# Kernel optimization log

Measured on AMD Instinct MI355X. Metric: run time of the kernel, lower is better.

The kernel has to match this reference:

```python
"""Hybrid interleaved decoder trunk: 4 post-norm (DeepNorm) residual layers.

Layer i uses token mixer (i mod 2): even layers run a causal multi-scale pooling mixer,
odd layers run a causal LongNet-style dilated sliding-window attention. In every layer
the active mixer shares ONE combined input projection and ONE output projection with a
4-head cross-attention into 256 fixed memory tokens (concatenated head groups). Every
layer then applies a PEER product-key expert-retrieval channel mixer.

Inputs:  x   (BATCH, SEQ, D_MODEL) float32
         mem (BATCH, 256, D_MODEL) float32
         per-layer weights (see setup_inputs)
Output:  (BATCH, SEQ, D_MODEL)
"""
import jax, jax.numpy as jnp
from jax import lax

D_MODEL = 2048
BATCH = 8
SEQ = 4096
DEPTH = 4

N_MEM = 256
HEAD_DIM = 128
MIX_WIDTH = D_MODEL
MEM_HEADS = 4
MEM_WIDTH = MEM_HEADS * HEAD_DIM
LOCAL_WIDTH = MIX_WIDTH - MEM_WIDTH
POOL_WINDOWS = (2, 4, 8, 16)
POOL_GROUP = LOCAL_WIDTH // len(POOL_WINDOWS)
DIL_PATTERNS = ((128, 1), (512, 4), (2048, 16))
DIL_HEADS_PER_GROUP = LOCAL_WIDTH // HEAD_DIM // len(DIL_PATTERNS)
DIL_GROUP_WIDTH = DIL_HEADS_PER_GROUP * HEAD_DIM
Q_BLOCK = 128
N_MIXERS = 2
N_POOL_LAYERS = (DEPTH + 1) // 2
N_DIL_LAYERS = DEPTH // 2
PEER_HEADS = 8
PEER_N_KEYS = 128
PEER_EXPERTS = PEER_N_KEYS * PEER_N_KEYS
PEER_TOPK = 16
PEER_QDIM = 256
PEER_HALF = PEER_QDIM // 2
PEER_CHUNK = 128
DEEPNORM_ALPHA = (2 * DEPTH) ** 0.25
DEEPNORM_BETA = (8 * DEPTH) ** -0.25
LN_EPS = 1e-5
NEG = -1e30


def layer_norm(z, g, b):
    zf = z.astype(jnp.float32)
    mu = jnp.mean(zf, axis=-1, keepdims=True)
    var = jnp.mean(jnp.square(zf - mu), axis=-1, keepdims=True)
    return ((zf - mu) * lax.rsqrt(var + LN_EPS) * g.astype(jnp.float32)
            + b.astype(jnp.float32)).astype(z.dtype)


def pool_mixer(p, w_pool, s_pool):
    """p: (B,S,LOCAL_WIDTH). Per channel group: trailing mean over window w (cumsum form,
    count excludes padding) minus the token, per-group linear map, per-channel scale."""
    B, S, _ = p.shape
    pf = p.astype(jnp.float32)
    csum = jnp.cumsum(pf, axis=1)
    t = jnp.arange(S)
    outs = []
    for g, w in enumerate(POOL_WINDOWS):
        sl = slice(g * POOL_GROUP, (g + 1) * POOL_GROUP)
        cg = csum[..., sl]
        lower = jnp.pad(cg[:, :S - w], ((0, 0), (w, 0), (0, 0)))
        cnt = jnp.minimum(t + 1, w).astype(jnp.float32)[None, :, None]
        diff = ((cg - lower) / cnt - pf[..., sl]).astype(p.dtype)
        outs.append(diff @ w_pool[g])
    return jnp.concatenate(outs, axis=-1) * s_pool


def dilated_attention(q, k, v):
    """q,k,v: (B,S,LOCAL_WIDTH), 3 head groups x 4 heads. Causal dilated windows with
    keys gathered by stride; group outputs weighted by normalised softmax denominators."""
    B, S, _ = q.shape
    nb = S // Q_BLOCK
    starts = jnp.arange(nb) * Q_BLOCK
    scale = HEAD_DIM ** -0.5
    outs, lses = [], []
    for g, (window, dil) in enumerate(DIL_PATTERNS):
        sl = slice(g * DIL_GROUP_WIDTH, (g + 1) * DIL_GROUP_WIDTH)
        qg = q[..., sl].reshape(B, S, DIL_HEADS_PER_GROUP, HEAD_DIM)
        kg = k[..., sl].reshape(B, S, DIL_HEADS_PER_GROUP, HEAD_DIM)
        vg = v[..., sl].reshape(B, S, DIL_HEADS_PER_GROUP, HEAD_DIM)
        offs = dil * jnp.arange(window // dil + 1)

        def block(start, qg=qg, kg=kg, vg=vg, offs=offs):
            t = start + jnp.arange(Q_BLOCK)
            idx = t[:, None] - offs[None, :]
            valid = idx >= 0
            idx = jnp.maximum(idx, 0)
            qb = lax.dynamic_slice_in_dim(qg, start, Q_BLOCK, axis=1)
            kb = jnp.take(kg, idx, axis=1)
            vb = jnp.take(vg, idx, axis=1)
            s = jnp.einsum('bqhd,bqjhd->bhqj', qb, kb).astype(jnp.float32) * scale
            s = jnp.where(valid[None, None], s, NEG)
            lse = jax.nn.logsumexp(s, axis=-1)
            pr = jnp.exp(s - lse[..., None]).astype(vb.dtype)
            o = jnp.einsum('bhqj,bqjhd->bqhd', pr, vb)
            return o, lse

        o, lse = lax.map(block, starts)
        outs.append(o.transpose(1, 0, 2, 3, 4).reshape(B, S, DIL_HEADS_PER_GROUP, HEAD_DIM))
        lses.append(lse.transpose(1, 0, 3, 2).reshape(B, S, DIL_HEADS_PER_GROUP))
    alpha = jax.nn.softmax(jnp.stack(lses, axis=0), axis=0)
    merged = [outs[g] * alpha[g][..., None].astype(outs[g].dtype) for g in range(len(DIL_PATTERNS))]
    return jnp.concatenate(merged, axis=2).reshape(B, S, LOCAL_WIDTH)


def memory_attention(qm, mem, w_kv):
    """qm: (B,S,MEM_WIDTH); mem: (B,N_MEM,D). Full softmax over memory tokens."""
    B, S, _ = qm.shape
    kv = mem @ w_kv
    km = kv[..., :MEM_WIDTH].reshape(B, -1, MEM_HEADS, HEAD_DIM)
    vm = kv[..., MEM_WIDTH:].reshape(B, -1, MEM_HEADS, HEAD_DIM)
    qh = qm.reshape(B, S, MEM_HEADS, HEAD_DIM)
    s = jnp.einsum('bshd,bmhd->bhsm', qh, km).astype(jnp.float32) * (HEAD_DIM ** -0.5)
    pr = jax.nn.softmax(s, axis=-1).astype(vm.dtype)
    return jnp.einsum('bhsm,bmhd->bshd', pr, vm).reshape(B, S, MEM_WIDTH)


def peer_ffn(x, w_q, sub_keys, u, v):
    """PEER: 8 product-key heads retrieve top-16 of 16384 single-neuron experts each."""
    B, S, D = x.shape
    xt = x.reshape(-1, PEER_CHUNK, D)

    def chunk(xc):
        q = (xc @ w_q).reshape(PEER_CHUNK, PEER_HEADS, 2, PEER_HALF)
        s = jnp.einsum('chpk,hpnk->chpn', q, sub_keys).astype(jnp.float32)
        v1, i1 = lax.top_k(s[:, :, 0], PEER_TOPK)
        v2, i2 = lax.top_k(s[:, :, 1], PEER_TOPK)
        cand = (v1[..., :, None] + v2[..., None, :]).reshape(PEER_CHUNK, PEER_HEADS, PEER_TOPK * PEER_TOPK)
        cidx = (i1[..., :, None] * PEER_N_KEYS + i2[..., None, :]).reshape(PEER_CHUNK, PEER_HEADS, PEER_TOPK * PEER_TOPK)
        sv, sel = lax.top_k(cand, PEER_TOPK)
        eidx = jnp.take_along_axis(cidx, sel, axis=-1)
        gate = jax.nn.softmax(sv, axis=-1)
        u_sel = u[eidx]
        a = jnp.einsum('cd,chkd->chk', xc, u_sel).astype(jnp.float32)
        wgt = (gate * jax.nn.gelu(a, approximate=False)).astype(xc.dtype)
        v_sel = v[eidx]
        return jnp.einsum('chk,chkd->cd', wgt, v_sel)

    return lax.map(chunk, xt).reshape(B, S, D)


def setup_inputs(seed: int = 0) -> dict:
    key = jax.random.key(seed)
    ks = jax.random.split(key, 18)

    def nrm(k, shape, scale):
        return jax.random.normal(k, shape, jnp.float32) * scale

    s_in = D_MODEL ** -0.5
    beta = DEEPNORM_BETA
    x = nrm(ks[0], (BATCH, SEQ, D_MODEL), 1.0)
    mem = nrm(ks[1], (BATCH, N_MEM, D_MODEL), 1.0)
    w_in_a = jnp.concatenate([nrm(ks[2], (N_POOL_LAYERS, D_MODEL, LOCAL_WIDTH), s_in * beta),
                              nrm(ks[3], (N_POOL_LAYERS, D_MODEL, MEM_WIDTH), s_in)], axis=-1)
    w_pool = nrm(ks[4], (N_POOL_LAYERS, len(POOL_WINDOWS), POOL_GROUP, POOL_GROUP), POOL_GROUP ** -0.5)
    s_pool = 1.0 + nrm(ks[5], (N_POOL_LAYERS, LOCAL_WIDTH), 0.1)
    w_in_b = jnp.concatenate([nrm(ks[6], (N_DIL_LAYERS, D_MODEL, 2 * LOCAL_WIDTH), s_in),
                              nrm(ks[7], (N_DIL_LAYERS, D_MODEL, LOCAL_WIDTH), s_in * beta),
                              nrm(ks[8], (N_DIL_LAYERS, D_MODEL, MEM_WIDTH), s_in)], axis=-1)
    w_mem_kv = jnp.concatenate([nrm(ks[9], (DEPTH, D_MODEL, MEM_WIDTH), s_in),
                                nrm(ks[10], (DEPTH, D_MODEL, MEM_WIDTH), s_in * beta)], axis=-1)
    w_o = nrm(ks[11], (DEPTH, MIX_WIDTH, D_MODEL), MIX_WIDTH ** -0.5 * beta)
    ln_g = 1.0 + nrm(ks[12], (DEPTH, 2, D_MODEL), 0.05)
    ln_b = nrm(ks[13], (DEPTH, 2, D_MODEL), 0.02)
    peer_wq = nrm(ks[14], (DEPTH, D_MODEL, PEER_HEADS * PEER_QDIM), s_in)
    peer_keys = nrm(ks[15], (DEPTH, PEER_HEADS, 2, PEER_N_KEYS, PEER_HALF), PEER_HALF ** -0.5)
    peer_u = nrm(ks[16], (DEPTH, PEER_EXPERTS, D_MODEL), s_in)
    peer_v = nrm(ks[17], (DEPTH, PEER_EXPERTS, D_MODEL), beta * PEER_HEADS ** -0.5)
    return {"x": x, "mem": mem, "w_in_a": w_in_a, "w_pool": w_pool, "s_pool": s_pool,
            "w_in_b": w_in_b, "w_mem_kv": w_mem_kv, "w_o": w_o, "ln_g": ln_g, "ln_b": ln_b,
            "peer_wq": peer_wq, "peer_keys": peer_keys, "peer_u": peer_u, "peer_v": peer_v}


def reference(x, mem, w_in_a, w_pool, s_pool, w_in_b, w_mem_kv, w_o, ln_g, ln_b,
              peer_wq, peer_keys, peer_u, peer_v):
    ia = 0
    ib = 0
    for i in range(DEPTH):
        if i % N_MIXERS == 0:
            h = x @ w_in_a[ia]
            local = pool_mixer(h[..., :LOCAL_WIDTH], w_pool[ia], s_pool[ia])
            qm = h[..., LOCAL_WIDTH:]
            ia += 1
        else:
            h = x @ w_in_b[ib]
            q = h[..., :LOCAL_WIDTH]
            k = h[..., LOCAL_WIDTH:2 * LOCAL_WIDTH]
            v = h[..., 2 * LOCAL_WIDTH:3 * LOCAL_WIDTH]
            local = dilated_attention(q, k, v)
            qm = h[..., 3 * LOCAL_WIDTH:]
            ib += 1
        mem_out = memory_attention(qm, mem, w_mem_kv[i])
        mix = jnp.concatenate([local, mem_out], axis=-1) @ w_o[i]
        x = layer_norm(DEEPNORM_ALPHA * x + mix, ln_g[i, 0], ln_b[i, 0])
        ffn = peer_ffn(x, peer_wq[i], peer_keys[i], peer_u[i], peer_v[i])
        x = layer_norm(DEEPNORM_ALPHA * x + ffn, ln_g[i, 1], ln_b[i, 1])
    return x
```

## Files before the change

kernel.hip:

```cpp
#include <hip/hip_runtime.h>
#include <stdint.h>
#define PG8_ALIGN_DEFAULT true
#define PG8_SP2_DEFAULT true
namespace pg8 {
#define PG8_LAS __attribute__((address_space(3)))
typedef unsigned short bf16_t;
typedef short bf16x8 __attribute__((ext_vector_type(8)));
typedef float f32x4 __attribute__((ext_vector_type(4)));
typedef unsigned u32x4 __attribute__((ext_vector_type(4)));
constexpr int BM = 256, BK = 64, HALF = 128, HTB = HALF * BK * 2  , STAGE_BYTES = 8 * HTB, NXCD = 8, WGM = 8;

__host__ __device__ __forceinline__ int lds_byte(int r, int c) { const int st = (r >> 4) * 2 + (c >> 5), rr = r & 15, cc = c & 31, ob = rr * 64 + cc * 2; return st * 1024 + (ob ^ (((ob >> 9) & 1) << 5)); }
__host__ __device__ __forceinline__ void stage_rc(int b, int& R, int& C) { const int st = b / 1024, sb = b % 1024, swz = sb ^ (((sb >> 9) & 1) << 5); R = (st >> 1) * 16 + swz / 64; C = (st & 1) * 32 + (swz % 64) / 2; }
__host__ __device__ __forceinline__ int perm32(int rho) { const int n = rho >> 4, i = rho & 15; return 8 * (i >> 2) + 4 * n + (i & 3); }

struct Unit { int pm, pn; };
struct Gemm { const bf16_t* A; const bf16_t* Bt; int M, N, K, bdil; };

struct StaticOrder {
    int nM, nN, nwg, G, c;
    __host__ __device__ void init(int M, int N, int G_, int c_) { nM = M / BM; nN = N / BM; nwg = nM * nN; G = G_; c = c_; }
    __host__ __device__ bool next(int i, Unit& u) const {
        const long L = (long)i * G + c; if (L >= nwg) return false;
        int wgid = (int)L; { const int q = nwg / NXCD, r = nwg % NXCD, xcd = wgid % NXCD, off = wgid / NXCD; wgid = (xcd < r ? xcd * (q + 1) : r * (q + 1) + (xcd - r) * q) + off; }
// ... 656 lines not shown
        for (int it = 0; it < 24 && amax <= 3.5f * sc; ++it) { sc *= 0.5f; }
        sb = __float_as_uint(sc) >> 16;
    } else sb = pk_bf16(amax * (1.0f / 6.0f), 0.f) & 0xffffu;
    const float s2 = __uint_as_float(sb << 16);
    const float inv = s2 > 0.f ? 1.0f / s2 : 0.f;
    unsigned q[4];
#pragma unroll
    for (int d = 0; d < 4; ++d) { unsigned r = 0u;
        r = __builtin_amdgcn_cvt_scalef32_pk_fp4_f32(r, clamp6(v[2 * d].x * inv), clamp6(v[2 * d].y * inv), 1.0f, 0);
        r = __builtin_amdgcn_cvt_scalef32_pk_fp4_f32(r, clamp6(v[2 * d].z * inv), clamp6(v[2 * d].w * inv), 1.0f, 1);
        r = __builtin_amdgcn_cvt_scalef32_pk_fp4_f32(r, clamp6(v[2 * d + 1].x * inv), clamp6(v[2 * d + 1].y * inv), 1.0f, 2);
        r = __builtin_amdgcn_cvt_scalef32_pk_fp4_f32(r, clamp6(v[2 * d + 1].z * inv), clamp6(v[2 * d + 1].w * inv), 1.0f, 3);
        q[d] = r; }
    uint4 o; o.x = q[0]; o.y = q[1]; o.z = q[2]; o.w = q[3];
    *(uint4*)(dst + (size_t)row * ROWB + lane * 16) = o;
    *(unsigned short*)(dst + (size_t)row * ROWB + 1024 + lane * 2) = (unsigned short)sb;
}
template <bool GROUPED>
__device__ __forceinline__ void quant_phase(const float* src, unsigned char* dst, int nrows) {
    const int tid = otid(), bid = obid(); const int lane = tid & 63; const int wave = bid * NWAVE + (tid >> 6), nw = gridDim.x * NWAVE;
    for (int row = wave; row < nrows; row += 3 * nw) {
        float4 va[8], vb[8], vc[8];
        const int r1 = row + nw, r2 = row + 2 * nw;
#pragma unroll
        for (int c = 0; c < 8; ++c) va[c] = *(const float4*)(src + (size_t)row * DM + c * 256 + lane * 4);
        if (r1 < nrows) {
#pragma unroll
            for (int c = 0; c < 8; ++c) vb[c] = *(const float4*)(src + (size_t)r1 * DM + c * 256 + lane * 4); }
        if (r2 < nrows) {
#pragma unroll
            for (int c = 0; c < 8; ++c) vc[c] = *(const float4*)(src + (size_t)r2 * DM + c * 256 + lane * 4); }
        __builtin_amdgcn_sched_barrier(0);
        quant_row<GROUPED>(va, dst, row, lane);
        if (r1 < nrows) quant_row<GROUPED>(vb, dst, r1, lane);
        if (r2 < nrows) quant_row<GROUPED>(vc, dst, r2, lane);
    }
}

__device__ __forceinline__ void transpose_wave(const float* src, int lds_, bf16_t* dst, int ldd, int k0, int n0, LAS float* tile, int lane) {
    float4 v[8];
#pragma unroll
    for (int it = 0; it < 8; ++it) v[it] = *(const float4*)(src + (size_t)(k0 + it * 8 + (lane >> 3)) * lds_ + n0 + (lane & 7) * 4);
#pragma unroll
    for (int it = 0; it < 8; ++it) { LAS float* t = tile + (it * 8 + (lane >> 3)) * 33 + (lane & 7) * 4; t[0] = v[it].x; t[1] = v[it].y; t[2] = v[it].z; t[3] = v[it].w; }
    __builtin_amdgcn_fence(__ATOMIC_RELEASE, "wavefront"); __builtin_amdgcn_wave_barrier(); __builtin_amdgcn_fence(__ATOMIC_ACQUIRE, "wavefront");
#pragma unroll
    for (int it = 0; it < 4; ++it) { const int n = it * 8 + (lane >> 3), kc = (lane & 7) * 8; float f[8];
#pragma unroll
        for (int j = 0; j < 8; ++j) f[j] = tile[(kc + j) * 33 + n];
        uint4 o; o.x = pk_bf16(f[0], f[1]); o.y = pk_bf16(f[2], f[3]); o.z = pk_bf16(f[4], f[5]); o.w = pk_bf16(f[6], f[7]);
        *(uint4*)(dst + (size_t)(n0 + n) * ldd + k0 + kc) = o; }
    __builtin_amdgcn_fence(__ATOMIC_RELEASE, "wavefront"); __builtin_amdgcn_wave_barrier(); __builtin_amdgcn_fence(__ATOMIC_ACQUIRE, "wavefront");
}
__device__ __forceinline__ void prologue_phase(const Params& p, LAS unsigned char* lds) {
    const size_t WSQ = (size_t)DM * DM;
    cvt_x_phase(p.x, p.xq, p.xres, (size_t)NT * DM / 4);
    cvt_phase(p.mem, p.membf, (size_t)NB_ * NMEM * DM / 8);
    LAS float* sm = (LAS float*)lds;
    const int bid = obid();
    {
        const int tidw = otid(); const int lanew = tidw & 63, wvw = tidw >> 6;
        LAS float* wt = sm + wvw * (64 * 33);
        for (int it = bid * NWAVE + wvw; it < 23552; it += gridDim.x * NWAVE) {
            if (it < 10240) { const int ib = it / 5120, r = it % 5120, nt = r % 160, kt = r / 160;
                const int n0 = nt * 32, drow = n0 < 3072 ? n0 : (n0 < 4608 ? n0 + 512 : n0 - 1536);
                transpose_wave(p.w_in_b + (size_t)ib * DM * 5120 + n0, 5120, (ib == 0 ? p.wt_in1 : p.wt_in3) + (size_t)drow * DM, DM, kt * 64, 0, wt, lanew); }
            else if (it < 11264) { const int j = it - 10240, ia = j / 512, r = j % 512, nt = r % 16, kt = r / 16;
                transpose_wave(p.w_in_a + (size_t)ia * WSQ + LOCALW, DM, (ia == 0 ? p.wt_in0 : p.wt_in2) + (size_t)LOCALW * DM, DM, kt * 64, nt * 32, wt, lanew); }
            else if (it < 15360) { const int j = it - 11264, l = j / 1024, r = j % 1024, nt = r % 32, kt = r / 32;
                const int n0 = nt * 32; bf16_t* dst = (n0 < 512 ? p.wt_k : p.wt_v) + (size_t)(l * 512 + (n0 & 511)) * DM;
                transpose_wave(p.w_mem_kv + (size_t)l * DM * 1024 + n0, 1024, dst, DM, kt * 64, 0, wt, lanew); }
            else { const int j = it - 15360, l = j / 2048, r = j % 2048, nt = r % 64, kt = r / 64;
                transpose_wave(p.w_o + (size_t)l * WSQ, DM, p.wt_o + (size_t)l * WSQ, DM, kt * 64, nt * 32, wt, lanew); }
        }
        __syncthreads();
    }
    fold_stream(p, lds);
}

__device__ __forceinline__ void pool_add(float (&s)[8], const uint4 v, float sg) {
    s[0] += sg * bf_lo(v.x); s[1] += sg * bf_hi(v.x); s[2] += sg * bf_lo(v.y); s[3] += sg * bf_hi(v.y); s[4] += sg * bf_lo(v.z); s[5] += sg * bf_hi(v.z); s[6] += sg * bf_lo(v.w); s[7] += sg * bf_hi(v.w);
}
__device__ __forceinline__ void pool_phase(const bf16_t* h, unsigned char* mixq) {
    const int tid = otid(), bid = obid();
    for (int item = bid * NTHR + tid; item < NB_ * 64 * 192; item += gridDim.x * NTHR) {
        const int c = (item % 192) * 8, run = (item / 192) & 63, b = item / (192 * 64);
        const int w = 2 << (c / 384), t0 = run * 64;
        const bf16_t* base = h + (size_t)b * SEQ * DM + c;
        float s[8];
#pragma unroll
        for (int j = 0; j < 8; ++j) s[j] = 0.f;
        {
            uint4 wv[16];
#pragma unroll
            for (int i = 1; i <= 16; ++i) { const int t = t0 - i; wv[i - 1] = (i <= w && t >= 0) ? *(const uint4*)(base + (size_t)t * DM) : make_uint4(0u, 0u, 0u, 0u); }
#pragma unroll
            for (int i = 0; i < 16; ++i) pool_add(s, wv[i], 1.0f);
        }
#pragma unroll 1
        for (int tb = 0; tb < 64; tb += 8) {
            uint4 cu[8], ol[8];
#pragma unroll
            for (int j = 0; j < 8; ++j) { const int t = t0 + tb + j; cu[j] = *(const uint4*)(base + (size_t)t * DM);
                ol[j] = (t - w >= 0) ? *(const uint4*)(base + (size_t)(t - w) * DM) : make_uint4(0u, 0u, 0u, 0u); }
#pragma unroll
            for (int j = 0; j < 8; ++j) { const int t = t0 + tb + j;
                pool_add(s, cu[j], 1.0f); pool_add(s, ol[j], -1.0f);
                const float inv = 1.0f / (float)((t + 1) < w ? (t + 1) : w);
                uint2 o;
                o.x = pk4_e4m3(s[0] * inv - bf_lo(cu[j].x), s[1] * inv - bf_hi(cu[j].x), s[2] * inv - bf_lo(cu[j].y), s[3] * inv - bf_hi(cu[j].y));
                o.y = pk4_e4m3(s[4] * inv - bf_lo(cu[j].z), s[5] * inv - bf_hi(cu[j].z), s[6] * inv - bf_lo(cu[j].w), s[7] * inv - bf_hi(cu[j].w));
                *(uint2*)(mixq + ((size_t)b * SEQ + t) * DM + c) = o; }
        }
    }
}

// ... 106 lines not shown
        constexpr int VN = NTL <= 4 ? 2 : 1;
        rawv raw[VN][8];
#define ATT_VT(T) (vtptr + (size_t)(((T) >= t_lo ? (T) : t_lo)) * 16384)
#pragma unroll
        for (int t = 0; t < VN; ++t) if (t < NTL) tile_ld_vt(raw[t], ATT_VT(t), vs, lane);
        __builtin_amdgcn_sched_barrier(0);
#pragma unroll
        for (int t = 0; t < NTL; ++t) {
            tile_st_vt(raw[t % VN], wb, lane);
            ATT_WSYNC();
            __builtin_amdgcn_sched_barrier(0);
            if (t + VN < NTL) tile_ld_vt(raw[t % VN], ATT_VT(t + VN), vs, lane);
            __builtin_amdgcn_sched_barrier(0);
#pragma unroll
            for (int s = 0; s < 2; ++s) { const bf16x8 pf = __builtin_bit_cast(bf16x8, P[t][s]);
                bf16x8 vf[4];
#pragma unroll
                for (int dt = 0; dt < 4; ++dt) vf[dt] = *(const LAS bf16x8*)(wb + (dt * 32 + c) * VPITCH + s * 32 + hf * 16);
#pragma unroll
                for (int dt = 0; dt < 4; ++dt) o[dt] = __builtin_amdgcn_mfma_f32_32x32x16_bf16(vf[dt], pf, o[dt], 0, 0, 0); }
            ATT_WSYNC();
            __builtin_amdgcn_sched_barrier(0);
        }
#undef ATT_VT
    }
}
__device__ __forceinline__ void attn_load_q(bf16x8 (&qf)[8], const bf16_t* q, size_t qs, int lane, LAS unsigned char* wb) {
    rawv raw[8]; tile_ld_rows(raw, q, qs, lane);
    tile_st_rows(raw, wb, lane);
    ATT_WSYNC();
#pragma unroll
    for (int s = 0; s < 8; ++s) qf[s] = *(const LAS bf16x8*)(wb + (lane & 31) * KPITCH + s * 32 + (lane >> 5) * 16);
    ATT_WSYNC();
}
__device__ __forceinline__ float attn_store(const f32x16 (&o)[4], float m, float l, bf16_t* outp, size_t os, int lane, LAS unsigned char* wb) {
    const int c = lane & 31, hf = lane >> 5;
    const float lt = l + __shfl_xor(l, 32), inv = 1.0f / lt;
    typedef unsigned lu2s __attribute__((ext_vector_type(2)));
#pragma unroll
    for (int dt = 0; dt < 4; ++dt)
#pragma unroll
        for (int i = 0; i < 4; ++i) {
            lu2s w; w[0] = pk_bf16(o[dt][4 * i + 0] * inv, o[dt][4 * i + 1] * inv); w[1] = pk_bf16(o[dt][4 * i + 2] * inv, o[dt][4 * i + 3] * inv);
            *(LAS lu2s*)(wb + c * KPITCH + (dt * 32 + 8 * i + 4 * hf) * 2) = w;
        }
    ATT_WSYNC();
#pragma unroll
    for (int i = 0; i < 8; ++i) { const int r = 4 * i + (lane >> 4); const rawv v = *(const LAS rawv*)(wb + r * KPITCH + (lane & 15) * 16);
        *(rawv*)((char*)outp + (size_t)r * os * 2 + (lane & 15) * 16) = v; }
    ATT_WSYNC();
    return m + __builtin_amdgcn_logf(lt);
}

__device__ __forceinline__ void attn_store_q(const f32x16 (&o)[4], float l, unsigned char* outp, size_t os, int lane, LAS unsigned char* ws) {
    const int c = lane & 31, hf = lane >> 5;
    const float lt = l + __shfl_xor(l, 32), inv = 1.0f / lt;
#pragma unroll
    for (int ps = 0; ps < 2; ++ps) {
        if ((c >> 4) == ps) {
#pragma unroll
            for (int dt = 0; dt < 4; ++dt)
#pragma unroll
                for (int i = 0; i < 4; ++i)
                    *(LAS unsigned*)(ws + (c & 15) * 144 + dt * 32 + 8 * i + 4 * hf) = pk4_e4m3(o[dt][4 * i + 0] * inv, o[dt][4 * i + 1] * inv, o[dt][4 * i + 2] * inv, o[dt][4 * i + 3] * inv);
        }
        ATT_WSYNC();
#pragma unroll
        for (int u = 0; u < 2; ++u) { const int r = u * 8 + (lane >> 3); const rawv v = *(const LAS rawv*)(ws + r * 144 + (lane & 7) * 16);
            *(rawv*)(outp + (size_t)(ps * 16 + r) * os + (lane & 7) * 16) = v; }
        ATT_WSYNC();
    }
}
constexpr int MVPITCH = 528, MEMK_OFF = 6144, MEMV_OFF = MEMK_OFF + 256 * KPITCH, MEM_LDS_END = MEMV_OFF + 128 * MVPITCH;
__device__ __forceinline__ void memattn_fill(const bf16_t* kmat, const bf16_t* vtm, int layer, int b, int hh, LAS unsigned char* lds, int tid) {
    const bf16_t* kp = kmat + (size_t)(b * NMEM) * KVLD + layer * 512 + hh * HD;
    const bf16_t* vp = vtm + (size_t)(layer * 512 + hh * HD) * KVLD + b * NMEM;
    rawv rk[8], rv[8];
#pragma unroll
    for (int i = 0; i < 8; ++i) { const int pc = tid + i * NTHR; rk[i] = *(const rawv*)(kp + (size_t)(pc >> 4) * KVLD + (pc & 15) * 8); }
#pragma unroll
    for (int i = 0; i < 8; ++i) { const int pc = tid + i * NTHR; rv[i] = *(const rawv*)(vp + (size_t)(pc >> 5) * KVLD + (pc & 31) * 8); }
#pragma unroll
    for (int i = 0; i < 8; ++i) { const int pc = tid + i * NTHR; *(LAS rawv*)(lds + MEMK_OFF + (pc >> 4) * KPITCH + (pc & 15) * 16) = rk[i]; }
#pragma unroll
    for (int i = 0; i < 8; ++i) { const int pc = tid + i * NTHR; *(LAS rawv*)(lds + MEMV_OFF + (pc >> 5) * MVPITCH + (pc & 31) * 16) = rv[i]; }
}
template <bool FIRST>
__device__ __forceinline__ void memattn_chunk(const bf16x8 (&qf)[8], int T0, float& m, float& l, f32x16 (&o)[4], int lane, LAS unsigned char* lds) {
    const int c = lane & 31, hf = lane >> 5;
    const int krow = (c & 0x13) | ((c & 4) << 1) | ((c & 8) >> 1);
    f32x16 S[4];
#pragma unroll
    for (int t = 0; t < 4; ++t) {
#pragma unroll
        for (int v = 0; v < 16; ++v) S[t][v] = 0.f;
#pragma unroll
        for (int s4 = 0; s4 < 8; s4 += 4) {
            bf16x8 kf[4];
#pragma unroll
            for (int s = 0; s < 4; ++s) kf[s] = *(const LAS bf16x8*)(lds + MEMK_OFF + ((T0 + t) * 32 + krow) * KPITCH + (s4 + s) * 32 + hf * 16);
#pragma unroll
            for (int s = 0; s < 4; ++s) S[t] = __builtin_amdgcn_mfma_f32_32x32x16_bf16(kf[s], qf[s4 + s], S[t], 0, 0, 0);
        }
    }
    float mx = -__builtin_inff();
#pragma unroll
// ... 8 lines not shown
#pragma unroll
            for (int v = 0; v < 16; ++v) o[dt][v] = 0.f;
    } else { const float corr = __builtin_amdgcn_exp2f(m - mn); l *= corr;
#pragma unroll
        for (int dt = 0; dt < 4; ++dt)
#pragma unroll
            for (int v = 0; v < 16; ++v) o[dt][v] *= corr; }
    m = mn;
    float ps = 0.f;
#pragma unroll
    for (int t = 0; t < 4; ++t) {
        float p[16];
#pragma unroll
        for (int v = 0; v < 16; ++v) { p[v] = __builtin_amdgcn_exp2f(S[t][v] - mn); ps += p[v]; }
#pragma unroll
        for (int s = 0; s < 2; ++s) {
            typedef unsigned u32x4v __attribute__((ext_vector_type(4)));
            u32x4v pw; pw.x = pk_bf16(p[8 * s + 0], p[8 * s + 1]); pw.y = pk_bf16(p[8 * s + 2], p[8 * s + 3]); pw.z = pk_bf16(p[8 * s + 4], p[8 * s + 5]); pw.w = pk_bf16(p[8 * s + 6], p[8 * s + 7]);
            const bf16x8 pf = __builtin_bit_cast(bf16x8, pw);
            bf16x8 vf[4];
#pragma unroll
            for (int dt = 0; dt < 4; ++dt) vf[dt] = *(const LAS bf16x8*)(lds + MEMV_OFF + (dt * 32 + c) * MVPITCH + ((T0 + t) * 32 + s * 16 + hf * 8) * 2);
#pragma unroll
            for (int dt = 0; dt < 4; ++dt) o[dt] = __builtin_amdgcn_mfma_f32_32x32x16_bf16(vf[dt], pf, o[dt], 0, 0, 0);
        }
    }
    l += ps;
}
__device__ __forceinline__ void memattn_task(const bf16_t* h, int ldh, int qoff, int tok0, int hh, unsigned char* mixq, int lane, LAS unsigned char* lds, LAS unsigned char* ws) {
    bf16x8 qf[8];
    {
        const char* qb = (const char*)(h + (size_t)tok0 * ldh + qoff + hh * HD);
        rawv raw[8];
#pragma unroll
        for (int i = 0; i < 8; ++i) raw[i] = *(const rawv*)(qb + (size_t)(4 * i + (lane >> 4)) * ldh * 2 + (lane & 15) * 16);
        const int c = lane & 31, hf = lane >> 5;
#pragma unroll
        for (int s = 0; s < 8; ++s) qf[s] = (bf16x8){0, 0, 0, 0, 0, 0, 0, 0};
#pragma unroll
        for (int ps = 0; ps < 4; ++ps) {
            *(LAS rawv*)(ws + (lane >> 4) * KPITCH + (lane & 15) * 16) = raw[2 * ps]; *(LAS rawv*)(ws + (4 + (lane >> 4)) * KPITCH + (lane & 15) * 16) = raw[2 * ps + 1];
            ATT_WSYNC();
#pragma unroll
            for (int s = 0; s < 8; ++s) { const bf16x8 t = *(const LAS bf16x8*)(ws + (c & 7) * KPITCH + s * 32 + hf * 16); if ((c >> 3) == ps) qf[s] = t; }
            ATT_WSYNC();
        }
    }
    float m = -__builtin_inff(), l = 0.f; f32x16 o[4];
    memattn_chunk<true>(qf, 0, m, l, o, lane, lds);
    memattn_chunk<false>(qf, 4, m, l, o, lane, lds);
    attn_store_q(o, l, mixq + (size_t)tok0 * DM + LOCALW + hh * HD, (size_t)DM, lane, ws);
}

template <bool DIL>
__device__ __forceinline__ void attn_phase(const bf16_t* h, int ldh, int qoff, const bf16_t* vtd, const bf16_t* kmat, const bf16_t* vtm, int layer, bf16_t* mix, unsigned char* mixq, LAS unsigned char* lds) {
    const int tid = otid(), bid = obid(); const int lane0 = tid & 63, wv = tid >> 6;
    LAS float* lseb = (LAS float*)lds;
    LAS unsigned char* wb = lds + 6144 + wv * WBUF;
    for (int bt = bid; bt < 256; bt += gridDim.x) {
        const int pi = (bt & 7) * 4 + (bt >> 6), c8 = (bt >> 3) & 7, b = pi >> 2, hh = pi & 3;
        const int tokb = b * SEQ + c8 * 512;
        if (DIL) {
            for (int wt = wv; wt < 48; wt += NWAVE) {
                int lane = lane0; asm volatile("" : "+v"(lane));
                const int g = wt >> 4, idx = wt & 15;
                const int dil = g == 0 ? 1 : (g == 1 ? 4 : 16), Lg = SEQ / dil;
                const int r = g == 0 ? 0 : (g == 1 ? (idx >> 2) : idx), tile = g == 0 ? idx : (g == 1 ? (idx & 3) : 0);
                const int i0 = c8 * (512 / dil) + tile * 32;
                const size_t rs = (size_t)dil * ldh;
                const bf16_t* base = h + (size_t)(b * SEQ + r) * ldh + g * 512 + hh * HD;
                bf16x8 qf[8]; attn_load_q(qf, base + (size_t)i0 * rs, rs, lane, wb);
                const bf16_t* kp = base + LOCALW + (long long)(i0 - 128) * (long long)rs;
                const bf16_t* vp = vtd + (size_t)g * 512 * NT + ((long long)(b * SEQ + r * Lg + i0 - 128) / 32) * 16384 + hh * HD * 32;
                int t_lo = (128 - i0) / 32; t_lo = t_lo < 0 ? 0 : t_lo;
                float m = -__builtin_inff(), l = 0.f; f32x16 o[4];
                attn_chunk<5, true>(qf, kp, rs, vp, (size_t)32, t_lo, true, true, m, l, o, lane, wb);
                const int tl = r + dil * (tile * 32);
                const float lse = attn_store(o, m, l, mix + (size_t)(tokb + tl) * DM + g * 512 + hh * HD, (size_t)dil * DM, lane, wb);
                if (lane < 32) lseb[g * 512 + tl + dil * lane] = lse;
            }
        }
        {
            int tz = tid; asm volatile("" : "+v"(tz));
            __syncthreads();
            memattn_fill(kmat, vtm, layer, b, hh, lds, tz);
            __syncthreads();
            for (int wt = wv; wt < 16; wt += NWAVE) { int lane = lane0; asm volatile("" : "+v"(lane)); memattn_task(h, ldh, qoff, tokb + wt * 32, hh, mixq, lane, lds, lds + MEM_LDS_END + wv * 2304); }
            if (!DIL) __syncthreads();
        }
        if (DIL) {
            asm volatile("s_waitcnt vmcnt(0)" ::: "memory");
            __syncthreads();
            for (int e = tid; e < 512 * 48; e += NTHR) {
                const int tk = e / 48, rem = e % 48, g = rem >> 4, pc = rem & 15;
                const float l0 = lseb[tk], l1 = lseb[512 + tk], l2 = lseb[1024 + tk];
                const float mx = fmaxf(l0, fmaxf(l1, l2));
                const float e0 = __builtin_amdgcn_exp2f(l0 - mx), e1 = __builtin_amdgcn_exp2f(l1 - mx), e2 = __builtin_amdgcn_exp2f(l2 - mx);
                const float al = (g == 0 ? e0 : (g == 1 ? e1 : e2)) / (e0 + e1 + e2);
                const size_t off = (size_t)(tokb + tk) * DM + g * 512 + hh * HD + pc * 8;
                const uint4 v = *(const uint4*)(mix + off);
                uint2 w; w.x = pk4_e4m3(bf_lo(v.x) * al, bf_hi(v.x) * al, bf_lo(v.y) * al, bf_hi(v.y) * al); w.y = pk4_e4m3(bf_lo(v.z) * al, bf_hi(v.z) * al, bf_lo(v.w) * al, bf_hi(v.w) * al);
                *(uint2*)(mixq + off) = w;
            }
            __syncthreads();
        }
    }
}

__device__ __forceinline__ void ln_phase(float* y, const float* gam, const float* bet, bf16_t* xb) {
    const int tid = otid(), bid = obid(); const int lane = tid & 63; const int wave = bid * NWAVE + (tid >> 6), nw = gridDim.x * NWAVE;
    for (int row = wave; row < NT; row += nw) {
        float4 v[8]; float s = 0.f;
#pragma unroll
        for (int c = 0; c < 8; ++c) { v[c] = *(const float4*)(y + (size_t)row * DM + c * 256 + lane * 4); s += (v[c].x + v[c].y) + (v[c].z + v[c].w); }
        const float mean = wave_sum(s) * (1.0f / DM); float q = 0.f;
#pragma unroll
        for (int c = 0; c < 8; ++c) { const float a = v[c].x - mean, b = v[c].y - mean, cc = v[c].z - mean, d = v[c].w - mean; q += (a * a + b * b) + (cc * cc + d * d); }
        const float rstd = rsqrtf(wave_sum(q) * (1.0f / DM) + LN_EPS);
#pragma unroll
        for (int c = 0; c < 8; ++c) {
            const int col = c * 256 + lane * 4; const float4 g4 = *(const float4*)(gam + col), b4 = *(const float4*)(bet + col);
            float4 o; o.x = (v[c].x - mean) * rstd * g4.x + b4.x; o.y = (v[c].y - mean) * rstd * g4.y + b4.y; o.z = (v[c].z - mean) * rstd * g4.z + b4.z; o.w = (v[c].w - mean) * rstd * g4.w + b4.w;
            *(float4*)(y + (size_t)row * DM + col) = o;
            uint2 pk; pk.x = pk_bf16(o.x, o.y); pk.y = pk_bf16(o.z, o.w); *(uint2*)(xb + (size_t)row * DM + col) = pk;
        }
    }
}

__device__ __forceinline__ void tk_insert(float (&L)[16], float x) {
#pragma unroll
    for (int i = 15; i >= 1; --i) L[i] = __builtin_amdgcn_fmed3f(L[i - 1], L[i], x);
    L[0] = fmaxf(L[0], x);
}
#define WAVE_SYNC() do { __builtin_amdgcn_fence(__ATOMIC_RELEASE, "wavefront"); __builtin_amdgcn_wave_barrier(); __builtin_amdgcn_fence(__ATOMIC_ACQUIRE, "wavefront"); } while (0)
__device__ __forceinline__ float dot32_fp4(const f32x2 (&x2)[16], const uint4 u) {
    const unsigned w[4] = {u.x, u.y, u.z, u.w};
    f32x2 p = {0.f, 0.f}, q = {0.f, 0.f};
#pragma unroll
    for (int d = 0; d < 4; ++d) {
        const f32x2 t0 = __builtin_amdgcn_cvt_scalef32_pk_f32_fp4(w[d], 1.0f, 0), t1 = __builtin_amdgcn_cvt_scalef32_pk_f32_fp4(w[d], 1.0f, 1);
        const f32x2 t2 = __builtin_amdgcn_cvt_scalef32_pk_f32_fp4(w[d], 1.0f, 2), t3 = __builtin_amdgcn_cvt_scalef32_pk_f32_fp4(w[d], 1.0f, 3);
        p = x2[4 * d + 0] * t0 + p; q = x2[4 * d + 1] * t1 + q; p = x2[4 * d + 2] * t2 + p; q = x2[4 * d + 3] * t3 + q; }
    p = p + q;
    return p.x + p.y;
}
__device__ __forceinline__ void axpy32_fp4(f32x2 (&acc)[16], float w_, const uint4 u) {
    const unsigned w[4] = {u.x, u.y, u.z, u.w};
    const f32x2 ww = {w_, w_};
#pragma unroll
    for (int d = 0; d < 4; ++d) {
        const f32x2 t0 = __builtin_amdgcn_cvt_scalef32_pk_f32_fp4(w[d], 1.0f, 0), t1 = __builtin_amdgcn_cvt_scalef32_pk_f32_fp4(w[d], 1.0f, 1);
        const f32x2 t2 = __builtin_amdgcn_cvt_scalef32_pk_f32_fp4(w[d], 1.0f, 2), t3 = __builtin_amdgcn_cvt_scalef32_pk_f32_fp4(w[d], 1.0f, 3);
        acc[4 * d + 0] = ww * t0 + acc[4 * d + 0]; acc[4 * d + 1] = ww * t1 + acc[4 * d + 1]; acc[4 * d + 2] = ww * t2 + acc[4 * d + 2]; acc[4 * d + 3] = ww * t3 + acc[4 * d + 3]; }
}
// ... 133 lines not shown
                U_COMPUTE(qa, sa, k); SCHED_FENCE();
                if (k + 16 < 128) ROW_LOAD(U8, qa, sa, k + 16); else ROW_LOAD(V8, qa, sa, 0);
                SCHED_FENCE();
                U_COMPUTE(qb, sb2, k + 8); SCHED_FENCE();
            }
            const float w0 = g0 * 0.5f * a0 * (1.0f + erff(a0 * 0.70710678118654752f)), w1 = g1 * 0.5f * a1 * (1.0f + erff(a1 * 0.70710678118654752f));
            f32x2 acc[16];
#pragma unroll
            for (int i = 0; i < 16; ++i) acc[i] = (f32x2){0.f, 0.f};
#pragma unroll 1
            for (int k = 0; k < 128; k += 16) {
                ROW_LOAD(V8, qb, sb2, k + 8); SCHED_FENCE();
                V_COMPUTE(qa, sa, k); SCHED_FENCE();
                if (k + 16 < 128) { ROW_LOAD(V8, qa, sa, k + 16); }
                SCHED_FENCE();
                V_COMPUTE(qb, sb2, k + 8); SCHED_FENCE();
            }
            float s = 0.f;
            {
                int l2 = ln; asm volatile("" : "+v"(l2));
                const float mu = ti == 0 ? mu4[0] : (ti == 1 ? mu4[1] : (ti == 2 ? mu4[2] : mu4[3])), rs = ti == 0 ? rs4[0] : (ti == 1 ? rs4[1] : (ti == 2 ? rs4[2] : rs4[3]));
#pragma unroll
                for (int c = 0; c < 8; ++c) { const uint2 yv = lds_ldu2(ybuf + c * 256 + l2 * 4); const float4 a = make_float4(bf_lo(yv.x), bf_hi(yv.x), bf_lo(yv.y), bf_hi(yv.y));
                    const float4 gg = lds_ld4(pl + c * 256 + l2 * 4), bb = lds_ld4(pl + 2048 + c * 256 + l2 * 4);
                    acc[c * 2 + 0] += (f32x2){ALPHA * ((a.x - mu) * rs * gg.x + bb.x), ALPHA * ((a.y - mu) * rs * gg.y + bb.y)};
                    acc[c * 2 + 1] += (f32x2){ALPHA * ((a.z - mu) * rs * gg.z + bb.z), ALPHA * ((a.w - mu) * rs * gg.w + bb.w)};
                    s += (acc[c * 2 + 0].x + acc[c * 2 + 0].y) + (acc[c * 2 + 1].x + acc[c * 2 + 1].y); }
            }
            const float mean = wave_sum(s) * (1.0f / DM); float q = 0.f;
#pragma unroll
            for (int i = 0; i < 16; ++i) { const float d0 = acc[i].x - mean, d1 = acc[i].y - mean; q += d0 * d0 + d1 * d1; }
            const float rstd = rsqrtf(wave_sum(q) * (1.0f / DM) + LN_EPS);
#pragma unroll
            for (int c = 0; c < 8; ++c) {
                const int col = c * 256 + ln * 4; const float4 ga = lds_ld4(pl + 4096 + col), ba = lds_ld4(pl + 6144 + col);
                float4 oa; oa.x = (acc[c * 2 + 0].x - mean) * rstd * ga.x + ba.x; oa.y = (acc[c * 2 + 0].y - mean) * rstd * ga.y + ba.y;
                oa.z = (acc[c * 2 + 1].x - mean) * rstd * ga.z + ba.z; oa.w = (acc[c * 2 + 1].y - mean) * rstd * ga.w + ba.w;
                if (fout) *(float4*)(fout + (size_t)tok * DM + col) = oa;
                else { { uint2 xb2; xb2.x = pk_bf16(oa.x, oa.y); xb2.y = pk_bf16(oa.z, oa.w); *(uint2*)(xres + (size_t)tok * DM + col) = xb2; }
                       *(unsigned*)(xq + (size_t)tok * DM + col) = pk4_e4m3(oa.x, oa.y, oa.z, oa.w); }
            }
        }
        WAVE_SYNC();
    }
}


__device__ __forceinline__ void table_slot(const Params& p, int l, int ph) {
    const int lo = ph == 0 ? 0 : (ph == 1 ? 10923 : 21846), hi = ph == 0 ? 10923 : (ph == 1 ? 21846 : 2 * NEXP);
    const int ulo = lo < NEXP ? lo : NEXP, uhi = hi < NEXP ? hi : NEXP, vlo = (lo > NEXP ? lo : NEXP) - NEXP, vhi = (hi > NEXP ? hi : NEXP) - NEXP;
    if (uhi > ulo) quant_phase<true>(p.peer_u + ((size_t)l * NEXP + ulo) * DM, p.U8 + ((size_t)l * NEXP + ulo) * ROWB, uhi - ulo);
    if (vhi > vlo) quant_phase<false>(p.peer_v + ((size_t)l * NEXP + vlo) * DM, p.V8 + ((size_t)l * NEXP + vlo) * ROWB, vhi - vlo);
}
constexpr int FP8_SCORE_FROM = 1;
constexpr int PEER_LDS_END = 8 * 12544 + 6 * 8192;
constexpr int MEM_SCR_END = MEM_LDS_END + 8 * 2304;
constexpr int LDS_MAIN0 = (MEM_SCR_END > pg8::STAGE_BYTES ? MEM_SCR_END : pg8::STAGE_BYTES);
constexpr int LDS_MAIN = LDS_MAIN0 > PEER_LDS_END ? LDS_MAIN0 : PEER_LDS_END;
constexpr int LDS_TOTAL = LDS_MAIN + 16;
__global__ __launch_bounds__(512, 2) void mega(Params p) {
    extern __shared__ __attribute__((aligned(16))) unsigned char shm[];
    LAS unsigned char* lds = (LAS unsigned char*)shm;
    volatile LAS unsigned* xb_words = (volatile LAS unsigned*)(lds + LDS_MAIN);
    if (threadIdx.x < 4) xb_words[threadIdx.x] = 0u;
    __syncthreads();
    XcdBarrier bar = xcd_barrier_post(p.bar, xb_words);
    const size_t WSQ = (size_t)DM * DM;
    const int G = (int)gridDim.x, c = (int)blockIdx.x;

    prologue_phase(p, lds);
    xcd_barrier(bar);
    {
        const int gt = obid() * NTHR + otid();
        if (gt < DEPTH * DM) { float a = 0.f, b = 0.f;
            for (int t = 0; t < 32; ++t) { a += p.pcs[(size_t)gt * 32 + t]; b += p.pbw[(size_t)gt * 32 + t]; }
            const int ly = gt >> 11, col = gt & 2047, hp = col >> 7, n = col & 127, pi = ly * DM + ((n >> 2) * 16 + hp) * 4 + (n & 3);
            p.cs[pi] = a; p.bw[pi] = b; } }
    {
        pg8::Gemm g; g.A = p.membf; g.Bt = p.wt_k; g.M = NB_ * NMEM; g.N = 2048; g.K = DM; g.bdil = 1;
        pg8::StaticOrder S; S.init(g.M, g.N, G, c); pg8::EpiBf16 E; E.O = p.kmat; E.cscale = nullptr; E.rscale = nullptr; E.ldc = KVLD; E.pad = 0;
        pg8::gemm_phase<pg8::EpiBf16, pg8::StaticOrder>(lds, g, S, E);
        g.A = p.wt_v; g.Bt = p.membf; E.O = p.vtm; S.init(g.M, g.N, G, (c + 64) % G);
        pg8::gemm_phase<pg8::EpiBf16, pg8::StaticOrder>(lds, g, S, E); }
    {
        wquant_rows(p.wt_in0, p.wq_in0, p.sc_in + 0 * 5120, 2048); wquant_rows(p.wt_in1, p.wq_in1, p.sc_in + 1 * 5120, 5120);
        wquant_rows(p.wt_in2, p.wq_in2, p.sc_in + 2 * 5120, 2048); wquant_rows(p.wt_in3, p.wq_in3, p.sc_in + 3 * 5120, 5120);
        wquant_rows(p.wt_o, p.wq_o, p.sc_o, DEPTH * DM); wquant_rows(p.wt_s + (size_t)FP8_SCORE_FROM * WSQ, p.wq_s + (size_t)FP8_SCORE_FROM * WSQ, p.sc_s + FP8_SCORE_FROM * DM, (DEPTH - FP8_SCORE_FROM) * DM); }
    xcd_barrier(bar);
    for (int l = 0; l < DEPTH; ++l) {
        const bool pool = (l & 1) == 0; const int ldh = pool ? DM : 3584;
        const unsigned char* wq_in = l == 0 ? p.wq_in0 : (l == 1 ? p.wq_in1 : (l == 2 ? p.wq_in2 : p.wq_in3));
        const float* sc_in = p.sc_in + (size_t)l * 5120;
        const bool late = ((obid() >> 3) & 1) == 0;
        if (!late) table_slot(p, l, 0);
        { pg8::Gemm g; g.A = (const bf16_t*)p.xq; g.Bt = (const bf16_t*)wq_in; g.M = NT; g.N = ldh; g.K = DM; g.bdil = 1;
          pg8::StaticOrder S; S.init(g.M, g.N, G, c); pg8::EpiBf16 E; E.O = p.h; E.cscale = sc_in; E.rscale = nullptr; E.ldc = ldh; E.pad = 0;
          pg8::gemm_phase<pg8::EpiBf16, pg8::StaticOrder, true>(lds, g, S, E);
          if (!pool) {
              for (int gi = 0; gi < 3; ++gi) {
                  g.A = (const bf16_t*)(wq_in + (size_t)(3584 + gi * 512) * DM); g.Bt = (const bf16_t*)p.xq; g.M = 512; g.N = NT; g.bdil = gi == 0 ? 1 : (gi == 1 ? 4 : 16);
                  S.init(g.M, g.N, G, c); E.O = p.vtd + (size_t)gi * 512 * NT; E.cscale = nullptr; E.rscale = sc_in + 3584 + gi * 512; E.ldc = VTLD; E.blk = 1;
                  pg8::gemm_phase<pg8::EpiBf16, pg8::StaticOrder, true>(lds, g, S, E); } } }
        if (late) table_slot(p, l, 0);
        xcd_barrier(bar);
        if (pool) { pool_phase(p.h, p.mixq); attn_phase<false>(p.h, ldh, ldh - MEMW, p.vtd, p.kmat, p.vtm, l, p.mix, p.mixq, lds); }
        else attn_phase<true>(p.h, ldh, ldh - MEMW, p.vtd, p.kmat, p.vtm, l, p.mix, p.mixq, lds);
        xcd_barrier(bar);
        if (!late) table_slot(p, l, 1);
        if (l >= FP8_SCORE_FROM) {
        { pg8::Gemm g; g.A = (const bf16_t*)p.mixq; g.Bt = (const bf16_t*)(p.wq_o + (size_t)l * WSQ); g.M = NT; g.N = DM; g.K = DM; g.bdil = 1;
          pg8::StaticOrder S; S.init(g.M, g.N, G, c); pg8::EpiResT<true> E; E.R = p.xres; E.Yb = p.xbf; E.cscale = p.sc_o + (size_t)l * DM; E.ldc = DM; E.alpha = ALPHA; E.part = p.part; E.Yq = p.yq;
          pg8::gemm_phase<pg8::EpiResT<true>, pg8::StaticOrder, true>(lds, g, S, E); }
// ... 79 lines not shown
```

Measured before the change: 8.118 ms.

## Split prologue waves, store dilated attention in fp8, add dynamic tile ticketing

```diff
diff --git a/kernel.hip b/kernel.hip
--- a/kernel.hip
+++ b/kernel.hip
@@ -732,16 +732,35 @@
         *(uint4*)(dst + (size_t)(n0 + n) * ldd + k0 + kc) = o; }
     __builtin_amdgcn_fence(__ATOMIC_RELEASE, "wavefront"); __builtin_amdgcn_wave_barrier(); __builtin_amdgcn_fence(__ATOMIC_ACQUIRE, "wavefront");
 }
+__device__ __forceinline__ void cvt_x_half(const float* src, unsigned char* d8, bf16_t* d16, size_t n4, int wv, int lane, int bid) {
+    const size_t wave = (size_t)bid * 4 + wv, nw = (size_t)gridDim.x * 4;
+    for (size_t w0 = wave * 512; w0 < n4; w0 += nw * 512) {
+        float4 v[8];
+#pragma unroll
+        for (int q = 0; q < 8; ++q) v[q] = ((const float4*)src)[w0 + q * 64 + lane];
+#pragma unroll
+        for (int q = 0; q < 8; ++q) { const size_t i = w0 + q * 64 + lane;
+            ((unsigned*)d8)[i] = pk4_e4m3(v[q].x, v[q].y, v[q].z, v[q].w);
+            uint2 o; o.x = pk_bf16(v[q].x, v[q].y); o.y = pk_bf16(v[q].z, v[q].w); ((uint2*)d16)[i] = o; }
+    }
+}
+__device__ __forceinline__ void cvt_half(const float* src, bf16_t* dst, size_t n8, int t256, int bid) {
+    for (size_t i = (size_t)bid * 256 + t256; i < n8; i += (size_t)gridDim.x * 256) {
+        const float4 a = ((const float4*)src)[2 * i], b = ((const float4*)src)[2 * i + 1];
+        uint4 o; o.x = pk_bf16(a.x, a.y); o.y = pk_bf16(a.z, a.w); o.z = pk_bf16(b.x, b.y); o.w = pk_bf16(b.z, b.w);
+        ((uint4*)dst)[i] = o;
+    }
+}
 __device__ __forceinline__ void prologue_phase(const Params& p, LAS unsigned char* lds) {
     const size_t WSQ = (size_t)DM * DM;
-    cvt_x_phase(p.x, p.xq, p.xres, (size_t)NT * DM / 4);
-    cvt_phase(p.mem, p.membf, (size_t)NB_ * NMEM * DM / 8);
     LAS float* sm = (LAS float*)lds;
     const int bid = obid();
     {
         const int tidw = otid(); const int lanew = tidw & 63, wvw = tidw >> 6;
         LAS float* wt = sm + wvw * (64 * 33);
-        for (int it = bid * NWAVE + wvw; it < 23552; it += gridDim.x * NWAVE) {
+        if (wvw < 4) { cvt_x_half(p.x, p.xq, p.xres, (size_t)NT * DM / 4, wvw, lanew, bid); cvt_half(p.mem, p.membf, (size_t)NB_ * NMEM * DM / 8, tidw, bid); }
+        else
+        for (int it = bid * 4 + (wvw - 4); it < 23552; it += gridDim.x * 4) {
             if (it < 10240) { const int ib = it / 5120, r = it % 5120, nt = r % 160, kt = r / 160;
                 const int n0 = nt * 32, drow = n0 < 3072 ? n0 : (n0 < 4608 ? n0 + 512 : n0 - 1536);
                 transpose_wave(p.w_in_b + (size_t)ib * DM * 5120 + n0, 5120, (ib == 0 ? p.wt_in1 : p.wt_in3) + (size_t)drow * DM, DM, kt * 64, 0, wt, lanew); }
@@ -954,6 +973,21 @@
     return m + __builtin_amdgcn_logf(lt);
 }
 
+__device__ __forceinline__ float attn_store8(const f32x16 (&o)[4], float m, float l, unsigned char* outp, size_t os, int lane, LAS unsigned char* wb) {
+    const int c = lane & 31, hf = lane >> 5;
+    const float lt = l + __shfl_xor(l, 32), inv = 1.0f / lt;
+#pragma unroll
+    for (int dt = 0; dt < 4; ++dt)
+#pragma unroll
+        for (int i = 0; i < 4; ++i)
+            *(LAS unsigned*)(wb + c * 144 + dt * 32 + 8 * i + 4 * hf) = pk4_e4m3(o[dt][4 * i + 0] * inv, o[dt][4 * i + 1] * inv, o[dt][4 * i + 2] * inv, o[dt][4 * i + 3] * inv);
+    ATT_WSYNC();
+#pragma unroll
+    for (int u = 0; u < 4; ++u) { const int r = u * 8 + (lane >> 3); const rawv v = *(const LAS rawv*)(wb + r * 144 + (lane & 7) * 16);
+        *(rawv*)(outp + (size_t)r * os + (lane & 7) * 16) = v; }
+    ATT_WSYNC();
+    return m + __builtin_amdgcn_logf(lt);
+}
 __device__ __forceinline__ void attn_store_q(const f32x16 (&o)[4], float l, unsigned char* outp, size_t os, int lane, LAS unsigned char* ws) {
     const int c = lane & 31, hf = lane >> 5;
     const float lt = l + __shfl_xor(l, 32), inv = 1.0f / lt;
@@ -1068,6 +1102,7 @@
     attn_store_q(o, l, mixq + (size_t)tok0 * DM + LOCALW + hh * HD, (size_t)DM, lane, ws);
 }
 
+constexpr int LDS_TICK_OFF = MEM_LDS_END + 8 * 2304 + 8;
 template <bool DIL>
 __device__ __forceinline__ void attn_phase(const bf16_t* h, int ldh, int qoff, const bf16_t* vtd, const bf16_t* kmat, const bf16_t* vtm, int layer, bf16_t* mix, unsigned char* mixq, LAS unsigned char* lds) {
     const int tid = otid(), bid = obid(); const int lane0 = tid & 63, wv = tid >> 6;
@@ -1077,7 +1112,13 @@
         const int pi = (bt & 7) * 4 + (bt >> 6), c8 = (bt >> 3) & 7, b = pi >> 2, hh = pi & 3;
         const int tokb = b * SEQ + c8 * 512;
         if (DIL) {
-            for (int wt = wv; wt < 48; wt += NWAVE) {
+            volatile LAS unsigned* tick = (volatile LAS unsigned*)(lds + LDS_TICK_OFF);
+            if (tid == 0) *tick = 0u;
+            __syncthreads();
+            for (;;) {
+                unsigned wt_ = 0u; if (lane0 == 0) wt_ = __hip_atomic_fetch_add((LAS unsigned*)(lds + LDS_TICK_OFF), 1u, __ATOMIC_RELAXED, __HIP_MEMORY_SCOPE_WORKGROUP);
+                const int wt = (int)__builtin_amdgcn_readfirstlane(wt_);
+                if (wt >= 48) break;
                 int lane = lane0; asm volatile("" : "+v"(lane));
                 const int g = wt >> 4, idx = wt & 15;
                 const int dil = g == 0 ? 1 : (g == 1 ? 4 : 16), Lg = SEQ / dil;
@@ -1092,7 +1133,7 @@
                 float m = -__builtin_inff(), l = 0.f; f32x16 o[4];
                 attn_chunk<5, true>(qf, kp, rs, vp, (size_t)32, t_lo, true, true, m, l, o, lane, wb);
                 const int tl = r + dil * (tile * 32);
-                const float lse = attn_store(o, m, l, mix + (size_t)(tokb + tl) * DM + g * 512 + hh * HD, (size_t)dil * DM, lane, wb);
+                const float lse = attn_store8(o, m, l, mixq + (size_t)(tokb + tl) * DM + g * 512 + hh * HD, (size_t)dil * DM, lane, wb);
                 if (lane < 32) lseb[g * 512 + tl + dil * lane] = lse;
             }
         }
@@ -1114,8 +1155,9 @@
                 const float e0 = __builtin_amdgcn_exp2f(l0 - mx), e1 = __builtin_amdgcn_exp2f(l1 - mx), e2 = __builtin_amdgcn_exp2f(l2 - mx);
                 const float al = (g == 0 ? e0 : (g == 1 ? e1 : e2)) / (e0 + e1 + e2);
                 const size_t off = (size_t)(tokb + tk) * DM + g * 512 + hh * HD + pc * 8;
-                const uint4 v = *(const uint4*)(mix + off);
-                uint2 w; w.x = pk4_e4m3(bf_lo(v.x) * al, bf_hi(v.x) * al, bf_lo(v.y) * al, bf_hi(v.y) * al); w.y = pk4_e4m3(bf_lo(v.z) * al, bf_hi(v.z) * al, bf_lo(v.w) * al, bf_hi(v.w) * al);
+                const uint2 v = *(const uint2*)(mixq + off);
+                const f32x2 a0 = __builtin_amdgcn_cvt_pk_f32_fp8((int)v.x, false), a1 = __builtin_amdgcn_cvt_pk_f32_fp8((int)v.x, true), a2 = __builtin_amdgcn_cvt_pk_f32_fp8((int)v.y, false), a3 = __builtin_amdgcn_cvt_pk_f32_fp8((int)v.y, true);
+                uint2 w; w.x = pk4_e4m3(a0.x * al, a0.y * al, a1.x * al, a1.y * al); w.y = pk4_e4m3(a2.x * al, a2.y * al, a3.x * al, a3.y * al);
                 *(uint2*)(mixq + off) = w;
             }
             __syncthreads();
@@ -1355,12 +1397,13 @@
     if (uhi > ulo) quant_phase<true>(p.peer_u + ((size_t)l * NEXP + ulo) * DM, p.U8 + ((size_t)l * NEXP + ulo) * ROWB, uhi - ulo);
     if (vhi > vlo) quant_phase<false>(p.peer_v + ((size_t)l * NEXP + vlo) * DM, p.V8 + ((size_t)l * NEXP + vlo) * ROWB, vhi - vlo);
 }
-constexpr int FP8_SCORE_FROM = 1;
+constexpr int FP8_SCORE_FROM = 0;
 constexpr int PEER_LDS_END = 8 * 12544 + 6 * 8192;
 constexpr int MEM_SCR_END = MEM_LDS_END + 8 * 2304;
 constexpr int LDS_MAIN0 = (MEM_SCR_END > pg8::STAGE_BYTES ? MEM_SCR_END : pg8::STAGE_BYTES);
 constexpr int LDS_MAIN = LDS_MAIN0 > PEER_LDS_END ? LDS_MAIN0 : PEER_LDS_END;
 constexpr int LDS_TOTAL = LDS_MAIN + 16;
+static_assert(LDS_TICK_OFF == LDS_MAIN + 8, "ticket word must sit in the control words behind the main LDS region");
 __global__ __launch_bounds__(512, 2) void mega(Params p) {
     extern __shared__ __attribute__((aligned(16))) unsigned char shm[];
     LAS unsigned char* lds = (LAS unsigned char*)shm;
```

Result: no change. 8.003 ms (-1.4%).
